# Kernel tuning notes

Hardware: AMD Instinct MI355X
Metric: run time of the kernel (lower is better)

## Reference

```python
"""Hybrid bidirectional encoder trunk: DEPTH post-norm (DeepNorm) layers.

Each layer:
  x <- LN1(alpha*x + 0.5*SwiGLU_1(x))                  (macaron half-step FFN)
  x <- LN2(alpha*x + W_o [DiffAttn(x) ; SWA_sink(x)])   (parallel head groups)
  x <- LN3(alpha*x + 0.5*SwiGLU_2(x))                  (macaron half-step FFN)
The mixer uses ONE combined input projection whose columns are split into the
differential-attention head group and the windowed GQA (with sink logits) head
group; both groups use rotary positions; outputs are concatenated over head
groups and passed through ONE output projection.

Inputs: x (BATCH, SEQ, D_MODEL) float32, positions (BATCH, SEQ) int32, weights.
Output: (BATCH, SEQ, D_MODEL).
"""
import math
import jax, jax.numpy as jnp
from jax import lax

D_MODEL = 1024
BATCH = 16
SEQ = 4096
DEPTH = 4

HEAD_DIM = 64
MIX_WIDTH = D_MODEL
DIFF_WIDTH = MIX_WIDTH // 2
DIFF_HEADS = DIFF_WIDTH // (2 * HEAD_DIM)
SWA_WIDTH = MIX_WIDTH - DIFF_WIDTH
SWA_Q_HEADS = SWA_WIDTH // HEAD_DIM
SWA_KV_HEADS = 2
SWA_GROUP = SWA_Q_HEADS // SWA_KV_HEADS
WINDOW = 128
BLOCK = 128
D_FF = ((8 * D_MODEL // 3 + 127) // 128) * 128
ROPE_THETA = 10000.0
ALPHA = (2.0 * DEPTH) ** 0.25
BETA = (8.0 * DEPTH) ** -0.25
LN_EPS = 1e-5
RMS_EPS = 1e-5

DQ = DIFF_HEADS * 2 * HEAD_DIM
DK = DIFF_HEADS * 2 * HEAD_DIM
DV = DIFF_HEADS * 2 * HEAD_DIM
SQ = SWA_Q_HEADS * HEAD_DIM
SK = SWA_KV_HEADS * HEAD_DIM
SV = SWA_KV_HEADS * HEAD_DIM
IN_COLS = DQ + DK + DV + SQ + SK + SV


def layer_norm(x, g, b):
    xf = x.astype(jnp.float32)
    mu = jnp.mean(xf, axis=-1, keepdims=True)
    var = jnp.mean(jnp.square(xf - mu), axis=-1, keepdims=True)
    y = (xf - mu) * lax.rsqrt(var + LN_EPS) * g.astype(jnp.float32) + b.astype(jnp.float32)
    return y.astype(x.dtype)


def swiglu(x, w_in, w_out):
    h = x @ w_in
    gate, up = h[..., :D_FF], h[..., D_FF:]
    return (jax.nn.silu(gate) * up) @ w_out


def rope_tables(positions):
    inv = jnp.power(ROPE_THETA, -jnp.arange(0, HEAD_DIM, 2, dtype=jnp.float32) / HEAD_DIM)
    ang = positions.astype(jnp.float32)[..., None] * inv
    ang = jnp.concatenate([ang, ang], axis=-1)[:, :, None, :]
    return jnp.cos(ang), jnp.sin(ang)


def apply_rope(t, cos, sin):
    half = HEAD_DIM // 2
    t1, t2 = t[..., :half], t[..., half:]
    rot = jnp.concatenate([-t2, t1], axis=-1)
    return (t * cos.astype(t.dtype) + rot * sin.astype(t.dtype)).astype(t.dtype)


def diff_attention(q, k, v, lam, subln_g, lambda_init):
    """Bidirectional differential attention, swept over 128-query blocks.
    q, k: (B,S,H,2,Dh) (rotary applied); v: (B,S,H,2Dh); lam: scalar."""
    B, S = q.shape[0], q.shape[1]
    nb = S // BLOCK
    scale = HEAD_DIM ** -0.5
    qb = q.reshape(B, nb, BLOCK, DIFF_HEADS, 2, HEAD_DIM).transpose(1, 0, 2, 3, 4, 5)

    def one_block(q_blk):
        s = jnp.einsum('bqhcd,bkhcd->bhcqk', q_blk, k).astype(jnp.float32) * scale
        p = jax.nn.softmax(s, axis=-1)
        a = p[:, :, 0] - lam * p[:, :, 1]
        return jnp.einsum('bhqk,bkhe->bqhe', a.astype(v.dtype), v)

    o = lax.map(one_block, qb)
    o = o.transpose(1, 0, 2, 3, 4).reshape(B, S, DIFF_HEADS, 2 * HEAD_DIM)
    of = o.astype(jnp.float32)
    of = of * lax.rsqrt(jnp.mean(jnp.square(of), axis=-1, keepdims=True) + RMS_EPS)
    of = of * subln_g.astype(jnp.float32) * (1.0 - lambda_init)
    return of.astype(v.dtype).reshape(B, S, DIFF_WIDTH)


def band_mask(S):
    nb = S // BLOCK
    qpos = jnp.arange(nb)[:, None, None] * BLOCK + jnp.arange(BLOCK)[None, :, None]
    kpos = (jnp.arange(nb)[:, None, None] - 1) * BLOCK + jnp.arange(3 * BLOCK)[None, None, :]
    return (jnp.abs(qpos - kpos) <= WINDOW) & (kpos >= 0) & (kpos < S)


def swa_sink_attention(q, k, v, sink, mask):
    """Centred sliding-window GQA (|i-j| <= WINDOW) with a per-head sink logit,
    computed in banded blocks. q: (B,S,Hq,Dh); k, v: (B,S,Hkv,Dh); sink: (Hq,)."""
    B, S = q.shape[0], q.shape[1]
    nb = S // BLOCK
    scale = HEAD_DIM ** -0.5
    qb = q.reshape(B, nb, BLOCK, SWA_KV_HEADS, SWA_GROUP, HEAD_DIM)

    def band(t):
        tp = jnp.pad(t, ((0, 0), (BLOCK, BLOCK), (0, 0), (0, 0)))
        tp = tp.reshape(B, nb + 2, BLOCK, SWA_KV_HEADS, HEAD_DIM)
        return jnp.concatenate([tp[:, :-2], tp[:, 1:-1], tp[:, 2:]], axis=2)

    kb, vb = band(k), band(v)
    s = jnp.einsum('bnqhgd,bnkhd->bnhgqk', qb, kb).astype(jnp.float32) * scale
    s = jnp.where(mask[None, :, None, None, :, :], s, -jnp.inf)
    sk = sink.astype(jnp.float32).reshape(1, 1, SWA_KV_HEADS, SWA_GROUP, 1, 1)
    m = jnp.maximum(jnp.max(s, axis=-1, keepdims=True), sk)
    e = jnp.exp(s - m)
    p = e / (jnp.sum(e, axis=-1, keepdims=True) + jnp.exp(sk - m))
    o = jnp.einsum('bnhgqk,bnkhd->bnqhgd', p.astype(v.dtype), vb)
    return o.reshape(B, S, SWA_WIDTH)


def hybrid_mixer(x, cos, sin, mask, w_in, w_out, lam_vec, subln_g, sink, lambda_init):
    B, S = x.shape[0], x.shape[1]
    h = x @ w_in
    o0 = 0
    dq = h[..., o0:o0 + DQ]; o0 += DQ
    dk = h[..., o0:o0 + DK]; o0 += DK
    dv = h[..., o0:o0 + DV]; o0 += DV
    sq = h[..., o0:o0 + SQ]; o0 += SQ
    sk = h[..., o0:o0 + SK]; o0 += SK
    sv = h[..., o0:o0 + SV]

    dq = apply_rope(dq.reshape(B, S, 2 * DIFF_HEADS, HEAD_DIM), cos, sin)
    dk = apply_rope(dk.reshape(B, S, 2 * DIFF_HEADS, HEAD_DIM), cos, sin)
    dq = dq.reshape(B, S, DIFF_HEADS, 2, HEAD_DIM)
    dk = dk.reshape(B, S, DIFF_HEADS, 2, HEAD_DIM)
    dv = dv.reshape(B, S, DIFF_HEADS, 2 * HEAD_DIM)
    lv = lam_vec.astype(jnp.float32)
    lam = jnp.exp(jnp.sum(lv[0] * lv[1])) - jnp.exp(jnp.sum(lv[2] * lv[3])) + lambda_init
    y_diff = diff_attention(dq, dk, dv, lam, subln_g, lambda_init)

    sq = apply_rope(sq.reshape(B, S, SWA_Q_HEADS, HEAD_DIM), cos, sin)
    sk = apply_rope(sk.reshape(B, S, SWA_KV_HEADS, HEAD_DIM), cos, sin)
    sv = sv.reshape(B, S, SWA_KV_HEADS, HEAD_DIM)
    y_swa = swa_sink_attention(sq, sk, sv, sink, mask)

    return jnp.concatenate([y_diff, y_swa], axis=-1) @ w_out


def setup_inputs(seed: int = 0) -> dict:
    key = jax.random.key(seed)
    ks = jax.random.split(key, 14)
    f32 = jnp.float32
    x = jax.random.normal(ks[0], (BATCH, SEQ, D_MODEL), f32)
    positions = jnp.broadcast_to(jnp.arange(SEQ, dtype=jnp.int32)[None, :], (BATCH, SEQ))
    col_scale = jnp.concatenate([
        jnp.ones((DQ + DK,), f32), jnp.full((DV,), BETA, f32),
        jnp.ones((SQ + SK,), f32), jnp.full((SV,), BETA, f32)])
    w_in = jax.random.normal(ks[1], (DEPTH, D_MODEL, IN_COLS), f32) * (D_MODEL ** -0.5) * col_scale
    w_out = jax.random.normal(ks[2], (DEPTH, MIX_WIDTH, D_MODEL), f32) * (MIX_WIDTH ** -0.5) * BETA
    diff_lambda = jax.random.normal(ks[3], (DEPTH, 4, HEAD_DIM), f32) * 0.1
    diff_subln_g = 1.0 + 0.02 * jax.random.normal(ks[4], (DEPTH, 2 * HEAD_DIM), f32)
    swa_sink = 0.5 * jax.random.normal(ks[5], (DEPTH, SWA_Q_HEADS), f32)
    ffn1_w_in = jax.random.normal(ks[6], (DEPTH, D_MODEL, 2 * D_FF), f32) * (D_MODEL ** -0.5)
    ffn1_w_out = jax.random.normal(ks[7], (DEPTH, D_FF, D_MODEL), f32) * (D_FF ** -0.5) * BETA
    ffn2_w_in = jax.random.normal(ks[8], (DEPTH, D_MODEL, 2 * D_FF), f32) * (D_MODEL ** -0.5)
    ffn2_w_out = jax.random.normal(ks[9], (DEPTH, D_FF, D_MODEL), f32) * (D_FF ** -0.5) * BETA
    ln_g = 1.0 + 0.02 * jax.random.normal(ks[10], (DEPTH, 3, D_MODEL), f32)
    ln_b = 0.02 * jax.random.normal(ks[11], (DEPTH, 3, D_MODEL), f32)
    return {"x": x, "positions": positions, "w_in": w_in, "w_out": w_out,
            "diff_lambda": diff_lambda, "diff_subln_g": diff_subln_g, "swa_sink": swa_sink,
            "ffn1_w_in": ffn1_w_in, "ffn1_w_out": ffn1_w_out,
            "ffn2_w_in": ffn2_w_in, "ffn2_w_out": ffn2_w_out,
            "ln_g": ln_g, "ln_b": ln_b}


def reference(x, positions, w_in, w_out, diff_lambda, diff_subln_g, swa_sink,
              ffn1_w_in, ffn1_w_out, ffn2_w_in, ffn2_w_out, ln_g, ln_b):
    S = x.shape[1]
    cos, sin = rope_tables(positions)
    mask = band_mask(S)
    for l in range(DEPTH):
        lambda_init = 0.8 - 0.6 * math.exp(-0.3 * l)
        x = layer_norm(ALPHA * x + 0.5 * swiglu(x, ffn1_w_in[l], ffn1_w_out[l]), ln_g[l, 0], ln_b[l, 0])
        mix = hybrid_mixer(x, cos, sin, mask, w_in[l], w_out[l], diff_lambda[l],
                           diff_subln_g[l], swa_sink[l], lambda_init)
        x = layer_norm(ALPHA * x + mix, ln_g[l, 1], ln_b[l, 1])
        x = layer_norm(ALPHA * x + 0.5 * swiglu(x, ffn2_w_in[l], ffn2_w_out[l]), ln_g[l, 2], ln_b[l, 2])
    return x
```

## Files before the change

### kernel.hip

```cpp
#include <hip/hip_runtime.h>
#include <hip/hip_cooperative_groups.h>
#include <cstdio>
#include <cstdint>
#include <cmath>
namespace cg = cooperative_groups;
namespace pg8 {
#define PG8_LAS __attribute__((address_space(3)))
typedef unsigned short bf16_t;
typedef short bf16x8 __attribute__((ext_vector_type(8)));
typedef float f32x4 __attribute__((ext_vector_type(4)));
typedef unsigned u32x4 __attribute__((ext_vector_type(4)));
constexpr int BM = 256, BK = 64, HALF = 128, HTB = HALF * BK * 2  , STAGE_BYTES = 8 * HTB, NXCD = 8, WGM = 8;

__host__ __device__ __forceinline__ int lds_byte(int r, int c) { const int st = (r >> 4) * 2 + (c >> 5), rr = r & 15, cc = c & 31, ob = rr * 64 + cc * 2; return st * 1024 + (ob ^ (((ob >> 9) & 1) << 5)); }
__host__ __device__ __forceinline__ void stage_rc(int b, int& R, int& C) { const int st = b / 1024, sb = b % 1024, swz = sb ^ (((sb >> 9) & 1) << 5); R = (st >> 1) * 16 + swz / 64; C = (st & 1) * 32 + (swz % 64) / 2; }
__host__ __device__ __forceinline__ int perm32(int rho) { const int n = rho >> 4, i = rho & 15; return 8 * (i >> 2) + 4 * n + (i & 3); }

struct Unit { int pm, pn; };
struct Gemm { const bf16_t* A; const bf16_t* Bt; int M, N, K; };

struct StaticOrder {
    int nM, nN, nwg, G, c;
    __host__ __device__ void init(int M, int N, int G_, int c_) { nM = M / BM; nN = N / BM; nwg = nM * nN; G = G_; c = c_; }
    __host__ __device__ bool next(int i, Unit& u) const {
        const long L = (long)i * G + c; if (L >= nwg) return false;
        int wgid = (int)L; { const int q = nwg / NXCD, r = nwg % NXCD, xcd = wgid % NXCD, off = wgid / NXCD; wgid = (xcd < r ? xcd * (q + 1) : r * (q + 1) + (xcd - r) * q) + off; }
        const int nig = WGM * nN, gid = wgid / nig, fm = gid * WGM, gsz = (nM - fm) < WGM ? (nM - fm) : WGM;
        u.pm = fm + ((wgid % nig) % gsz); u.pn = (wgid % nig) / gsz; return true;
    }
    __device__ __forceinline__ void a_ready(const Unit&) const {}
    __device__ __forceinline__ void done(const Unit&) const {}
};

typedef float f32x2_t __attribute__((ext_vector_type(2))); typedef __bf16 bf16x2_t __attribute__((ext_vector_type(2)));
__device__ __forceinline__ unsigned cvtpk(float lo, float hi) { f32x2_t v = {lo, hi}; bf16x2_t b = __builtin_convertvector(v, bf16x2_t); return __builtin_bit_cast(unsigned, b); }
__device__ __forceinline__ float silu_f(float g) { return g * __builtin_amdgcn_rcpf(1.0f + __builtin_amdgcn_exp2f(-1.4426950408889634f * g)); }

struct EpiSwiGLU {
    static constexpr bool PERM = true, AFTER_DRAIN = false;
    bf16_t* H; int ldh;
    __device__ __forceinline__ void operator()(const f32x4 (&acc)[2][2][4][2], const Unit& u, int wr, int wc, int fr, int fq) const {
        const int row0 = u.pm * BM + wr * 64 + fr, col0 = u.pn * HALF + wc * 32 + 8 * fq;
#pragma unroll
        for (int ai = 0; ai < 2; ++ai)
#pragma unroll
            for (int m = 0; m < 4; ++m) {
                const f32x4 g0 = acc[ai][0][m][0], g1 = acc[ai][0][m][1], u0 = acc[ai][1][m][0], u1 = acc[ai][1][m][1];
                u32x4 w;
                w.x = cvtpk(silu_f(g0[0]) * u0[0], silu_f(g0[1]) * u0[1]); w.y = cvtpk(silu_f(g0[2]) * u0[2], silu_f(g0[3]) * u0[3]);
                w.z = cvtpk(silu_f(g1[0]) * u1[0], silu_f(g1[1]) * u1[1]); w.w = cvtpk(silu_f(g1[2]) * u1[2], silu_f(g1[3]) * u1[3]);
                *(u32x4*)(H + (size_t)(row0 + ai * HALF + m * 16) * ldh + col0) = w;
                if (m & 1) asm volatile("" ::: "memory");
            }
    }
};
struct EpiRes {
    static constexpr bool PERM = true, AFTER_DRAIN = false;
    const float* xin; float* yout; float alpha, s;
    __device__ __forceinline__ void operator()(const f32x4 (&acc)[2][2][4][2], const Unit& u, int wr, int wc, int fr, int fq) const {
        const int row0 = u.pm * BM + wr * 64 + fr, col0 = u.pn * BM + wc * 32 + 8 * fq;
#pragma unroll
        for (int ai = 0; ai < 2; ++ai)
#pragma unroll
            for (int m = 0; m < 4; ++m) {
                const size_t off = (size_t)(row0 + ai * HALF + m * 16) * 1024 + col0;
                const f32x4 x00 = *(const f32x4*)(xin + off), x01 = *(const f32x4*)(xin + off + 4), x10 = *(const f32x4*)(xin + off + HALF), x11 = *(const f32x4*)(xin + off + HALF + 4);
                *(f32x4*)(yout + off) = x00 * alpha + acc[ai][0][m][0] * s; *(f32x4*)(yout + off + 4) = x01 * alpha + acc[ai][0][m][1] * s;
                *(f32x4*)(yout + off + HALF) = x10 * alpha + acc[ai][1][m][0] * s; *(f32x4*)(yout + off + HALF + 4) = x11 * alpha + acc[ai][1][m][1] * s;
                if (m & 1) asm volatile("" ::: "memory");
            }
    }
};
struct EpiQKV {
    static constexpr bool PERM = true, AFTER_DRAIN = false;
    bf16_t* O; const float* rope; float qscale;
    __device__ __forceinline__ void operator()(const f32x4 (&acc)[2][2][4][2], const Unit& u, int wr, int wc, int fr, int fq) const {
        const int pn = u.pn, row0 = u.pm * BM + wr * 64 + fr, col0 = pn * BM + wc * 32 + 8 * fq, i0 = 16 * (wc & 1) + 4 * fq;
        const bool anyrope = (pn != 4 && pn != 5);
        const float sc = (pn < 2 || pn == 6 || pn == 7) ? qscale : 1.0f;
#pragma unroll
        for (int ai = 0; ai < 2; ++ai)
#pragma unroll
            for (int m = 0; m < 4; ++m) {
                const int row = row0 + ai * HALF + m * 16;
                f32x4 cs = (f32x4){1.f, 1.f, 1.f, 1.f}, sn = (f32x4){0.f, 0.f, 0.f, 0.f};
                if (anyrope) { cs = *(const f32x4*)(rope + (size_t)row * 64 + i0); sn = *(const f32x4*)(rope + (size_t)row * 64 + 32 + i0); }
#pragma unroll
                for (int bj = 0; bj < 2; ++bj) {
                    const bool rp = anyrope && !(pn == 8 && bj == 1);
                    f32x4 v0 = acc[ai][bj][m][0], v1 = acc[ai][bj][m][1];
                    if (rp) {
                        const f32x4 a0 = v0, a1 = v1;
                        v0[0] = a0[0] * cs[0] - a0[1] * sn[0]; v0[1] = a0[1] * cs[0] + a0[0] * sn[0];
                        v0[2] = a0[2] * cs[1] - a0[3] * sn[1]; v0[3] = a0[3] * cs[1] + a0[2] * sn[1];
                        v1[0] = a1[0] * cs[2] - a1[1] * sn[2]; v1[1] = a1[1] * cs[2] + a1[0] * sn[2];
                        v1[2] = a1[2] * cs[3] - a1[3] * sn[3]; v1[3] = a1[3] * cs[3] + a1[2] * sn[3];
                    }
                    v0 = v0 * sc; v1 = v1 * sc;
                    u32x4 w; w.x = cvtpk(v0[0], v0[1]); w.y = cvtpk(v0[2], v0[3]); w.z = cvtpk(v1[0], v1[1]); w.w = cvtpk(v1[2], v1[3]);
                    *(u32x4*)(O + (size_t)row * 2304 + col0 + bj * HALF) = w;
                }
            }
    }
};

template <class Epi, class Sched, bool ALIGN_EPI = false, bool SP2 = false>
__device__ __forceinline__ void gemm_phase(PG8_LAS unsigned char* lds, const Gemm g, const Sched& S, const Epi& E) {
    int tid_ = threadIdx.x; asm volatile("" : "+v"(tid_));
    const int tid = tid_, wid = __builtin_amdgcn_readfirstlane(tid >> 6), lane = tid & 63, wr = wid >> 2, wc = wid & 3, fr = lane & 15, fq = lane >> 4;
    const int K = g.K, nt = K / BK;
    unsigned voffA[2], voffB[2];
#pragma unroll
    for (int i = 0; i < 2; ++i) { int R, C; stage_rc(tid * 16 + i * 8192, R, C); const int Rb = Epi::PERM ? ((R & ~31) + perm32(R & 31)) : R;
        voffA[i] = (unsigned)(R * K + C) * 2u; voffB[i] = (unsigned)(Rb * K + C) * 2u; }
    const size_t kstep = (size_t)(BK * 2);
    const size_t hstep = (size_t)HALF * K * 2;
    const size_t tstep = 2 * hstep;
    const unsigned ldsw = (unsigned)wid * 1024u;
    const int aoff = lds_byte(wr * 64 + fr, fq * 8), boff = lds_byte(wc * 32 + fr, fq * 8);
#define PG8_SA(b, h) (((b) * 2 + (h)) * HTB)
#define PG8_SB(b, h) ((4 + (b) * 2 + (h)) * HTB)
#define PG8_STAGE(bufoff, gbase, voff) do { _Pragma("unroll") for (int _i = 0; _i < 2; ++_i) \
        __builtin_amdgcn_global_load_lds((const unsigned*)((const char*)(gbase) + (voff)[_i]), (PG8_LAS unsigned*)(lds + (bufoff) + ldsw + _i * 8192), 16, 0, 0); } while (0)
#define PG8_LDA(dst, b, h) do { _Pragma("unroll") for (int m = 0; m < 4; ++m) _Pragma("unroll") for (int k = 0; k < 2; ++k) dst[m][k] = *(const PG8_LAS bf16x8*)(lds + PG8_SA(b, h) + aoff + m * 2048 + k * 1024); } while (0)
#define PG8_LDB(dst, b, h) do { _Pragma("unroll") for (int n = 0; n < 2; ++n) _Pragma("unroll") for (int k = 0; k < 2; ++k) dst[n][k] = *(const PG8_LAS bf16x8*)(lds + PG8_SB(b, h) + boff + n * 2048 + k * 1024); } while (0)
#define PG8_MMA(ai, bj, At, Bt) do { __builtin_amdgcn_s_setprio(1); _Pragma("unroll") for (int m = 0; m < 4; ++m) _Pragma("unroll") for (int n = 0; n < 2; ++n) _Pragma("unroll") for (int k = 0; k < 2; ++k) \
        acc[ai][bj][m][n] = __builtin_amdgcn_mfma_f32_16x16x32_bf16(Bt[n][k], At[m][k], acc[ai][bj][m][n], 0, 0, 0); __builtin_amdgcn_s_setprio(0); } while (0)
#define PG8_WAIT_V(n) asm volatile("s_waitcnt vmcnt(" #n ")" ::: "memory")
#define PG8_WAIT_L(n) asm volatile("s_waitcnt lgkmcnt(" #n ")" ::: "memory")
#define PG8_BAR __builtin_amdgcn_s_barrier()
#define PG8_SCHED __builtin_amdgcn_sched_barrier(0)
    Unit cur, nxt; int ui = 0;
    if (!S.next(0, cur)) return;
    f32x4 acc[2][2][4][2];
#pragma unroll
    for (int a = 0; a < 2; ++a)
#pragma unroll
        for (int b = 0; b < 2; ++b)
#pragma unroll
            for (int m = 0; m < 4; ++m)
#pragma unroll
                for (int n = 0; n < 2; ++n) acc[a][b][m][n] = (f32x4){0.f, 0.f, 0.f, 0.f};
    bf16x8 At[4][2], B0[2][2], B1[2][2];
    const char* cA = (const char*)g.A + (size_t)cur.pm * tstep; const char* cB = (const char*)g.Bt + (size_t)cur.pn * tstep;
    S.a_ready(cur);
    if constexpr (SP2) {
        PG8_STAGE(PG8_SB(0, 0), cB, voffB); PG8_STAGE(PG8_SB(0, 1), cB + hstep, voffB); PG8_STAGE(PG8_SA(0, 0), cA, voffA); PG8_STAGE(PG8_SA(0, 1), cA + hstep, voffA);
        if (wr == 1) PG8_BAR;
        PG8_WAIT_V(2); PG8_BAR;
        PG8_STAGE(PG8_SB(1, 0), cB + kstep, voffB); PG8_STAGE(PG8_SA(1, 0), cA + kstep, voffA); PG8_STAGE(PG8_SB(1, 1), cB + hstep + kstep, voffB);
        PG8_WAIT_V(6); PG8_BAR;
    } else {
        PG8_STAGE(PG8_SB(0, 0), cB, voffB); PG8_STAGE(PG8_SA(0, 0), cA, voffA); PG8_STAGE(PG8_SB(0, 1), cB + hstep, voffB); PG8_STAGE(PG8_SA(0, 1), cA + hstep, voffA);
        if (wr == 1) PG8_BAR;
        PG8_WAIT_V(4); PG8_BAR;
        PG8_STAGE(PG8_SB(1, 0), cB + kstep, voffB); PG8_STAGE(PG8_SA(1, 0), cA + kstep, voffA); PG8_STAGE(PG8_SB(1, 1), cB + hstep + kstep, voffB);
        PG8_WAIT_V(6); PG8_BAR;
    }
    for (;;) {
        const bool has_next = S.next(ui + 1, nxt);
        const char* nA = has_next ? (const char*)g.A + (size_t)nxt.pm * tstep : cA; const char* nB = has_next ? (const char*)g.Bt + (size_t)nxt.pn * tstep : cB;
        for (int t = 0; t < nt; t += 2) {
            const bool last = (t == nt - 2);
            const char* a1 = cA + (size_t)(t + 1) * kstep;
            const char* a2 = last ? nA : cA + (size_t)(t + 2) * kstep; const char* b2 = last ? nB : cB + (size_t)(t + 2) * kstep;
            const char* a3 = a2 + kstep; const char* b3 = b2 + kstep;
            if (last && has_next) S.a_ready(nxt);
            if constexpr (SP2) {
            PG8_LDB(B0, 0, 0); PG8_LDB(B1, 0, 1); PG8_SCHED; PG8_LDA(At, 0, 0); PG8_STAGE(PG8_SA(1, 1), a1 + hstep, voffA);
            PG8_WAIT_V(8); PG8_WAIT_L(0); PG8_BAR; PG8_MMA(0, 0, At, B0); PG8_MMA(0, 1, At, B1); PG8_BAR; PG8_SCHED;
            PG8_LDA(At, 0, 1); PG8_STAGE(PG8_SB(0, 0), b2, voffB); PG8_STAGE(PG8_SB(0, 1), b2 + hstep, voffB); PG8_STAGE(PG8_SA(0, 0), a2, voffA);
            PG8_WAIT_V(8); PG8_WAIT_L(0); PG8_BAR; PG8_MMA(1, 0, At, B0); PG8_MMA(1, 1, At, B1); PG8_BAR; PG8_SCHED;
            PG8_LDB(B0, 1, 0); PG8_LDB(B1, 1, 1); PG8_SCHED; PG8_LDA(At, 1, 0); PG8_STAGE(PG8_SA(0, 1), a2 + hstep, voffA);
            PG8_WAIT_V(8); PG8_WAIT_L(0); PG8_BAR; PG8_MMA(0, 0, At, B0); PG8_MMA(0, 1, At, B1); PG8_BAR; PG8_SCHED;
            PG8_LDA(At, 1, 1); PG8_STAGE(PG8_SB(1, 0), b3, voffB); PG8_STAGE(PG8_SB(1, 1), b3 + hstep, voffB); PG8_STAGE(PG8_SA(1, 0), a3, voffA);
            PG8_WAIT_V(8); PG8_WAIT_L(0); PG8_BAR; PG8_MMA(1, 0, At, B0); PG8_MMA(1, 1, At, B1); PG8_BAR; PG8_SCHED;
            } else {
            PG8_LDB(B0, 0, 0); PG8_SCHED; PG8_LDA(At, 0, 0); PG8_STAGE(PG8_SA(1, 1), a1 + hstep, voffA);
            PG8_WAIT_L(8); PG8_BAR; PG8_WAIT_L(0); PG8_MMA(0, 0, At, B0); PG8_BAR; PG8_SCHED;
            PG8_LDB(B1, 0, 1); PG8_STAGE(PG8_SB(0, 0), b2, voffB);
            PG8_BAR; PG8_WAIT_L(0); PG8_MMA(0, 1, At, B1); PG8_BAR;
            PG8_LDA(At, 0, 1); PG8_STAGE(PG8_SA(0, 0), a2, voffA);
            PG8_BAR; PG8_WAIT_L(0); PG8_MMA(1, 0, At, B0); PG8_BAR; PG8_SCHED;
            PG8_STAGE(PG8_SB(0, 1), b2 + hstep, voffB);
            PG8_WAIT_V(6); PG8_BAR; PG8_MMA(1, 1, At, B1); PG8_BAR;
            PG8_LDB(B0, 1, 0); PG8_SCHED; PG8_LDA(At, 1, 0); PG8_STAGE(PG8_SA(0, 1), a2 + hstep, voffA);
            PG8_WAIT_L(8); PG8_BAR; PG8_WAIT_L(0); PG8_MMA(0, 0, At, B0); PG8_BAR; PG8_SCHED;
            PG8_LDB(B1, 1, 1); PG8_STAGE(PG8_SB(1, 0), b3, voffB);
            PG8_BAR; PG8_WAIT_L(0); PG8_MMA(0, 1, At, B1); PG8_BAR;
            PG8_LDA(At, 1, 1); PG8_STAGE(PG8_SA(1, 0), a3, voffA);
            PG8_BAR; PG8_WAIT_L(0); PG8_MMA(1, 0, At, B0); PG8_BAR; PG8_SCHED;
            PG8_STAGE(PG8_SB(1, 1), b3 + hstep, voffB);
            PG8_WAIT_V(6); PG8_BAR; PG8_MMA(1, 1, At, B1); PG8_BAR;
            }
        }
        if constexpr (ALIGN_EPI) { if (wr == 0) PG8_BAR; }
        if constexpr (!Epi::AFTER_DRAIN) { E(acc, cur, wr, wc, fr, fq); S.done(cur); }
        if (!has_next) break;
#pragma unroll
        for (int a = 0; a < 2; ++a)
#pragma unroll
            for (int b = 0; b < 2; ++b)
#pragma unroll
                for (int m = 0; m < 4; ++m)
#pragma unroll
                    for (int n = 0; n < 2; ++n) acc[a][b][m][n] = (f32x4){0.f, 0.f, 0.f, 0.f};
        cur = nxt; cA = nA; cB = nB; ++ui;
        if constexpr (ALIGN_EPI) { if (wr == 1) PG8_BAR; }
    }
    PG8_WAIT_V(0);
    if constexpr (!ALIGN_EPI) { if (wr == 0) PG8_BAR; }
    PG8_BAR;
    if constexpr (Epi::AFTER_DRAIN) { E.fused(acc, cur, wr, wc, fr, fq, lds, wid, lane); S.done(cur); }
#undef PG8_SA
#undef PG8_SB
#undef PG8_STAGE
#undef PG8_LDA
#undef PG8_LDB
#undef PG8_MMA
#undef PG8_WAIT_V
#undef PG8_WAIT_L
#undef PG8_BAR
#undef PG8_SCHED
}
}

namespace att {
using pg8::bf16_t; using pg8::bf16x8; using pg8::f32x4; using pg8::u32x4; using pg8::cvtpk;
#define ALDS __attribute__((address_space(3)))
typedef float f32x16 __attribute__((ext_vector_type(16)));
typedef short s16x4 __attribute__((ext_vector_type(4)));
typedef unsigned u32x2 __attribute__((ext_vector_type(2)));
constexpr int PITCH = 2304;
constexpr float THR = 8.0f;
__device__ __forceinline__ void glds16(const void* gsrc, unsigned lds_dst) { unsigned keep;
    asm volatile("s_mov_b32 %0, m0\n\ts_mov_b32 m0, %2\n\ts_nop 0\n\tglobal_load_lds_dwordx4 %1, off\n\ts_mov_b32 m0, %0" : "=&s"(keep) : "v"(gsrc), "s"(lds_dst) : "memory"); }
__device__ __forceinline__ unsigned rfl(unsigned v) { return (unsigned)__builtin_amdgcn_readfirstlane((int)v); }
__device__ __forceinline__ int pi23(int x) { return (x & ~12) | ((x & 4) << 1) | ((x & 8) >> 1); }
__device__ __forceinline__ s16x4 vtr(const ALDS unsigned char* p) { return __builtin_bit_cast(s16x4, __builtin_amdgcn_ds_read_tr16_b64_v4i16((ALDS s16x4*)p)); }
__device__ __forceinline__ float halfswap_max(float v) { auto rr = __builtin_amdgcn_permlane32_swap(__float_as_uint(v), __float_as_uint(v), false, false); return fmaxf(__uint_as_float(rr[0]), __uint_as_float(rr[1])); }
__device__ __forceinline__ float halfswap_sum(float v) { auto rr = __builtin_amdgcn_permlane32_swap(__float_as_uint(v), __float_as_uint(v), false, false); return __uint_as_float(rr[0]) + __uint_as_float(rr[1]); }

template <int DV, bool BAND>
__device__ __forceinline__ float attn_core(ALDS unsigned char* ring, const int wid, const int lane,
                                           const bf16_t* Qw, const bf16_t* ksrc, const bf16_t* vsrc, const int koff,
                                           const int t0, const int t1, const int tq, const int qpos, const float m_init, float l, f32x16 (&o)[DV / 32]) {
    constexpr int NDB = DV / 32, SLOT = (DV == 128) ? 32768 : 16384, VOFF = (DV == 128) ? 16384 : 8192, ROWB = DV * 2, NP = (DV == 128) ? 4 : 2;
    const int r32 = lane & 31, hi = lane >> 5;
    const unsigned ring_a = (unsigned)(uintptr_t)ring;
    bf16x8 qr[4];
#pragma unroll
    for (int d0 = 0; d0 < 4; ++d0) qr[d0] = *(const bf16x8*)(Qw + (size_t)r32 * PITCH + d0 * 16 + hi * 8);
#define ATT_ISSUE(t_, so_) do { const size_t go_ = (size_t)(t_) * (64 * PITCH); const unsigned d_ = ring_a + (unsigned)(so_) + (unsigned)wid * 1024u; \
        glds16(ksrc + go_, rfl(d_)); \
        if (DV == 128) { glds16(ksrc + go_ + 64, rfl(d_ + 8192u)); glds16(vsrc + go_, rfl(ring_a + (unsigned)(so_) + (unsigned)VOFF + (unsigned)wid * 2048u)); \
                         glds16(vsrc + go_ + 4 * PITCH, rfl(ring_a + (unsigned)(so_) + (unsigned)VOFF + (unsigned)wid * 2048u + 1024u)); } \
        else { glds16(vsrc + go_, rfl(d_ + (unsigned)VOFF)); } } while (0)
    ATT_ISSUE(t0, 0);
    { const int tn = (t0 + 1 < t1) ? t0 + 1 : t1 - 1; ATT_ISSUE(tn, SLOT); }
    const int g = (lane >> 4) & 1, q4 = (lane & 15) >> 2, p = lane & 3, sw = (DV == 128) ? q4 : (q4 >> 1);
    int va[NDB];
#pragma unroll
    for (int db = 0; db < NDB; ++db) va[db] = VOFF + (8 * hi + q4) * ROWB + ((db ^ sw) << 6) + (2 * g + (p >> 1)) * 16 + 8 * (p & 1);
    const int ka = koff + hi * 1024 + r32 * 16;
    float m = m_init;
    f32x16 negm;
#pragma unroll
    for (int r = 0; r < 16; ++r) negm[r] = -m;
#pragma unroll
    for (int db = 0; db < NDB; ++db)
#pragma unroll
        for (int r = 0; r < 16; ++r) o[db][r] = 0.f;
    int s_cur = 0, s_n2 = 2 * SLOT;
    for (int t = t0; t < t1; ++t) {
        asm volatile("s_waitcnt vmcnt(%0)" :: "n"(NP) : "memory");
        asm volatile("s_waitcnt lgkmcnt(0)\n\ts_barrier" ::: "memory");
        { const int tn = (t + 2 < t1) ? t + 2 : t1 - 1; ATT_ISSUE(tn, s_n2); }
        const ALDS unsigned char* sb = ring + s_cur;
        f32x16 p0 = negm, p1 = negm;
#pragma unroll
        for (int d0 = 0; d0 < 4; ++d0) {
            const bf16x8 k0 = *(const ALDS bf16x8*)(sb + ka + d0 * 2048), k1 = *(const ALDS bf16x8*)(sb + ka + d0 * 2048 + 512);
            p0 = __builtin_amdgcn_mfma_f32_32x32x16_bf16(k0, qr[d0], p0, 0, 0, 0);
            p1 = __builtin_amdgcn_mfma_f32_32x32x16_bf16(k1, qr[d0], p1, 0, 0, 0);
        }
        if (BAND) {
            if (t == tq - 2 || t == tq + 2) {
                const int rel0 = t * 64 + 8 * hi - qpos;
#pragma unroll
                for (int r = 0; r < 16; ++r) { const int rel = rel0 + 16 * (r >> 3) + (r & 7);
                    if (rel < -128 || rel > 128) p0[r] = -INFINITY;
                    if (rel + 32 < -128 || rel + 32 > 128) p1[r] = -INFINITY; }
            }
        }
        float mx = fmaxf(p0[0], p1[0]);
#pragma unroll
        for (int r = 1; r < 16; ++r) mx = fmaxf(fmaxf(mx, p0[r]), p1[r]);
        mx = halfswap_max(mx);
        const bool first = (!BAND) && (t == t0);
        const float dl = first ? mx : ((mx > THR) ? mx : 0.f);
        if (__any(dl != 0.f)) {
            m += dl;
#pragma unroll
            for (int r = 0; r < 16; ++r) { p0[r] -= dl; p1[r] -= dl; negm[r] = -m; }
            const float f = first ? 1.f : __builtin_amdgcn_exp2f(-dl);
            l *= f;
#pragma unroll
            for (int db = 0; db < NDB; ++db)
#pragma unroll
                for (int r = 0; r < 16; ++r) o[db][r] *= f;
        }
        float s0 = 0.f, s1 = 0.f;
#pragma unroll
        for (int r = 0; r < 16; ++r) { p0[r] = __builtin_amdgcn_exp2f(p0[r]); p1[r] = __builtin_amdgcn_exp2f(p1[r]); s0 += p0[r]; s1 += p1[r]; }
        l += s0 + s1;
        bf16x8 pf[4];
        { u32x4 w;
          w.x = cvtpk(p0[0], p0[1]); w.y = cvtpk(p0[2], p0[3]); w.z = cvtpk(p0[4], p0[5]); w.w = cvtpk(p0[6], p0[7]); pf[0] = __builtin_bit_cast(bf16x8, w);
          w.x = cvtpk(p0[8], p0[9]); w.y = cvtpk(p0[10], p0[11]); w.z = cvtpk(p0[12], p0[13]); w.w = cvtpk(p0[14], p0[15]); pf[1] = __builtin_bit_cast(bf16x8, w);
          w.x = cvtpk(p1[0], p1[1]); w.y = cvtpk(p1[2], p1[3]); w.z = cvtpk(p1[4], p1[5]); w.w = cvtpk(p1[6], p1[7]); pf[2] = __builtin_bit_cast(bf16x8, w);
          w.x = cvtpk(p1[8], p1[9]); w.y = cvtpk(p1[10], p1[11]); w.z = cvtpk(p1[12], p1[13]); w.w = cvtpk(p1[14], p1[15]); pf[3] = __builtin_bit_cast(bf16x8, w); }
#pragma unroll
        for (int db = 0; db < NDB; ++db)
#pragma unroll
            for (int ks = 0; ks < 4; ++ks) {
                const s16x4 lo = vtr(sb + va[db] + ks * (16 * ROWB)), hh = vtr(sb + va[db] + ks * (16 * ROWB) + 4 * ROWB);
                const bf16x8 vf = (bf16x8){lo[0], lo[1], lo[2], lo[3], hh[0], hh[1], hh[2], hh[3]};
                o[db] = __builtin_amdgcn_mfma_f32_32x32x16_bf16(vf, pf[ks], o[db], 0, 0, 0);
            }
        s_cur = (s_cur == 2 * SLOT) ? 0 : s_cur + SLOT; s_n2 = (s_n2 == 2 * SLOT) ? 0 : s_n2 + SLOT;
    }
    asm volatile("s_waitcnt vmcnt(0) lgkmcnt(0)\n\ts_barrier" ::: "memory");
#undef ATT_ISSUE
    return l;
}

__device__ __forceinline__ void diff_unit(ALDS unsigned char* ring, const int wid, int lane, const bf16_t* qkv, bf16_t* ymix, const int u, const float lam, const float post, const float* subg) {
    asm volatile("" : "+v"(lane));
    const int bh = u >> 5, qb = u & 31, b = bh >> 2, h = bh & 3, comp = wid >> 2, wq = wid & 3, r32 = lane & 31, hi = lane >> 5;
    const size_t rowbase = (size_t)b * 4096;
    const int q0 = qb * 128 + wq * 32;
    const bf16_t* Qw = qkv + (rowbase + q0) * PITCH + h * 128 + comp * 64;
    const bf16_t* ksrc = qkv + (rowbase + pi23(lane)) * PITCH + 512 + h * 128 + wid * 8;
    const bf16_t* vsrc = qkv + (rowbase + 8 * wid + (lane >> 4)) * PITCH + 1024 + h * 128 + (((lane & 15) ^ ((lane >> 4) << 2)) * 8);
    f32x16 o[4];
    float l = attn_core<128, false>(ring, wid, lane, Qw, ksrc, vsrc, comp * 8192, 0, 64, 0, 0, 0.f, 0.f, o);
    l = halfswap_sum(l);
    const float inv = 1.0f / l;
    ALDS f32x4* X = (ALDS f32x4*)ring + (size_t)wq * (16 * 64);
    if (comp == 1) {
#pragma unroll
        for (int db = 0; db < 4; ++db)
#pragma unroll
            for (int rq = 0; rq < 4; ++rq) X[(db * 4 + rq) * 64 + lane] = (f32x4){o[db][4 * rq] * inv, o[db][4 * rq + 1] * inv, o[db][4 * rq + 2] * inv, o[db][4 * rq + 3] * inv};
    }
    asm volatile("s_waitcnt lgkmcnt(0)\n\ts_barrier" ::: "memory");
    if (comp == 0) {
        float ss = 0.f;
#pragma unroll
        for (int db = 0; db < 4; ++db)
#pragma unroll
            for (int rq = 0; rq < 4; ++rq) { const f32x4 o2 = X[(db * 4 + rq) * 64 + lane];
#pragma unroll
                for (int e = 0; e < 4; ++e) { const float d = o[db][4 * rq + e] * inv - lam * o2[e]; o[db][4 * rq + e] = d; ss += d * d; } }
        ss = halfswap_sum(ss);
        const float rs = rsqrtf(ss * (1.0f / 128.0f) + 1e-5f) * post;
        bf16_t* orow = ymix + (rowbase + q0 + r32) * 1024 + h * 128 + 4 * hi;
#pragma unroll
        for (int db = 0; db < 4; ++db)
#pragma unroll
            for (int rq = 0; rq < 4; ++rq) { const f32x4 gv = *(const f32x4*)(subg + 32 * db + 8 * rq + 4 * hi);
                u32x2 w; w.x = cvtpk(o[db][4 * rq] * rs * gv[0], o[db][4 * rq + 1] * rs * gv[1]); w.y = cvtpk(o[db][4 * rq + 2] * rs * gv[2], o[db][4 * rq + 3] * rs * gv[3]);
                *(u32x2*)(orow + 32 * db + 8 * rq) = w; }
    }
    asm volatile("s_waitcnt lgkmcnt(0)\n\ts_barrier" ::: "memory");
}

__device__ __forceinline__ void swa_unit(ALDS unsigned char* ring, const int wid, int lane, const bf16_t* qkv, bf16_t* ymix, const int u, const float* sink) {
    asm volatile("" : "+v"(lane));
    const int bkv = u >> 6, qblk = u & 63, b = bkv >> 1, kvh = bkv & 1, head = kvh * 4 + (wid >> 1), r32 = lane & 31, hi = lane >> 5;
    const size_t rowbase = (size_t)b * 4096;
    const int q0 = qblk * 64 + (wid & 1) * 32;
    const bf16_t* Qw = qkv + (rowbase + q0) * PITCH + 1536 + head * 64;
    const bf16_t* ksrc = qkv + (rowbase + pi23(lane)) * PITCH + 2048 + kvh * 64 + wid * 8;
    const bf16_t* vsrc = qkv + (rowbase + 8 * wid + (lane >> 3)) * PITCH + 2176 + kvh * 64 + (((lane & 7) ^ (((lane >> 4) & 1) << 2)) * 8);
    const int t0 = (qblk - 2 > 0) ? qblk - 2 : 0, t1 = ((qblk + 2 < 63) ? qblk + 2 : 63) + 1;
    f32x16 o[2];
    float l = attn_core<64, true>(ring, wid, lane, Qw, ksrc, vsrc, 0, t0, t1, qblk, q0 + r32, sink[head] * 1.4426950408889634f, (hi == 0) ? 1.0f : 0.0f, o);
    l = halfswap_sum(l);
    const float inv = 1.0f / l;
    bf16_t* orow = ymix + (rowbase + q0 + r32) * 1024 + 512 + head * 64 + 4 * hi;
#pragma unroll
    for (int db = 0; db < 2; ++db)
#pragma unroll
        for (int rq = 0; rq < 4; ++rq) { u32x2 w; w.x = cvtpk(o[db][4 * rq] * inv, o[db][4 * rq + 1] * inv); w.y = cvtpk(o[db][4 * rq + 2] * inv, o[db][4 * rq + 3] * inv);
            *(u32x2*)(orow + 32 * db + 8 * rq) = w; }
}
}

constexpr int NWAVES = 8;
constexpr int M = 65536, D = 1024, FF = 2816, NIN = 2304, SEQ = 4096, DEPTH = 4;
constexpr size_t MiB = 1u << 20;
constexpr size_t W1_OFF = 0, W1_B = (size_t)2 * FF * D * 2, W2_OFF = W1_OFF + W1_B, W2_B = (size_t)D * FF * 2, WIN_OFF = W2_OFF + W2_B, WIN_B = (size_t)NIN * D * 2,
                 WO_OFF = WIN_OFF + WIN_B, WO_B = (size_t)D * D * 2, W3_OFF = WO_OFF + WO_B, W4_OFF = W3_OFF + W1_B, WL_STRIDE = W4_OFF + W2_B;
constexpr size_t WS_W = 0, WS_ROPE = 160 * MiB, WS_XB = 176 * MiB, WS_H = 304 * MiB, WS_YM = 656 * MiB, WS_END = 784 * MiB;
static_assert(WL_STRIDE * DEPTH <= WS_ROPE && WS_ROPE + (size_t)M * 64 * 4 <= WS_XB && WS_XB + (size_t)M * D * 2 <= WS_H && WS_H + (size_t)M * FF * 2 <= WS_YM && WS_YM + (size_t)M * D * 2 <= WS_END, "d_ws map");
constexpr int LDS_BYTES = 147456;
constexpr float ALPHA = 1.681792830507429f;
constexpr float QSCALE = 0.125f * 1.4426950408889634f;

typedef unsigned short bf16;
typedef float f32x4 __attribute__((ext_vector_type(4)));
typedef unsigned v4u __attribute__((ext_vector_type(4)));
typedef unsigned v2u __attribute__((ext_vector_type(2)));
using pg8::cvtpk;

struct Args { const float* in[13]; float* out; unsigned char* ws; float inv[32]; float lam_init[4]; };

__device__ __forceinline__ float wave_sum(float v) {
#pragma unroll
    for (int o = 1; o < 64; o <<= 1) v += __shfl_xor(v, o);
    return v;
}
__device__ __forceinline__ int src_col(int type, int n) {
    if (type == 1) { const int pn = n >> 8, w = n & 255; return (w < 128) ? (128 * pn + w) : (FF + 128 * pn + (w - 128)); }
    if (type == 2) { const bool rp = (n < 1024) || (n >= 1536 && n < 2176); return rp ? ((n & ~63) + ((n & 63) >> 1) + 32 * (n & 1)) : n; }
    return n;
}
__device__ __forceinline__ void transpose_item(const float* W, int K, int N, int type, bf16* WT, ALDS float* scr, int item, int lane) {
    const int nblk = N / 32, kb = item / nblk, nb = item % nblk, k0 = 64 * kb, n0 = 32 * nb;
    const int sc = src_col(type, n0 + (lane & 31));
#pragma unroll 8
    for (int i = 0; i < 32; ++i) { const int kk = 2 * i + (lane >> 5); scr[kk * 33 + (lane & 31)] = W[(size_t)(k0 + kk) * N + sc]; }
    asm volatile("s_waitcnt lgkmcnt(0)" ::: "memory");
    const int c = lane & 7;
#pragma unroll
    for (int j = 0; j < 4; ++j) { const int n = (lane >> 3) + 8 * j; const ALDS float* s = scr + (8 * c) * 33 + n;
        v4u o; o.x = cvtpk(s[0 * 33], s[1 * 33]); o.y = cvtpk(s[2 * 33], s[3 * 33]); o.z = cvtpk(s[4 * 33], s[5 * 33]); o.w = cvtpk(s[6 * 33], s[7 * 33]);
        *(v4u*)(WT + (size_t)(n0 + n) * K + k0 + 8 * c) = o; }
    asm volatile("s_waitcnt lgkmcnt(0)" ::: "memory");
}
__device__ __forceinline__ void sincos_f32angle(float ang, float& c, float& s) {
    const double a = (double)ang, k = __builtin_rint(a * 0.63661977236758134308);
    double r = __builtin_fma(-k, 1.57079632679489655800e+00, a); r = __builtin_fma(-k, 6.12323399573676603587e-17, r);
    const double r2 = r * r;
    double sp = -1.0 / 1307674368000.0; sp = sp * r2 + 1.0 / 6227020800.0; sp = sp * r2 - 1.0 / 39916800.0; sp = sp * r2 + 1.0 / 362880.0; sp = sp * r2 - 1.0 / 5040.0; sp = sp * r2 + 1.0 / 120.0; sp = sp * r2 - 1.0 / 6.0;
    const double sn = r + r * r2 * sp;
    double cp = 1.0 / 20922789888000.0; cp = cp * r2 - 1.0 / 87178291200.0; cp = cp * r2 + 1.0 / 479001600.0; cp = cp * r2 - 1.0 / 3628800.0; cp = cp * r2 + 1.0 / 40320.0; cp = cp * r2 - 1.0 / 720.0; cp = cp * r2 + 1.0 / 24.0; cp = cp * r2 - 0.5;
    const double cn = 1.0 + r2 * cp;
    const int q = ((int)k) & 3;
    const double cc = (q == 0) ? cn : (q == 1) ? -sn : (q == 2) ? -cn : sn;
    const double ss = (q == 0) ? sn : (q == 1) ? cn : (q == 2) ? -sn : -cn;
    c = (float)cc; s = (float)ss;
}
__device__ __forceinline__ void ln_row(const float* xrow, const float* g, const float* bta, float* orow, bf16* brow, int lane) {
    asm volatile("" : "+v"(lane));
    const f32x4* xr = (const f32x4*)xrow + lane;
    f32x4 v[4]; float s = 0.f;
#pragma unroll
    for (int j = 0; j < 4; ++j) { v[j] = xr[64 * j]; s += (v[j][0] + v[j][1]) + (v[j][2] + v[j][3]); }
    const float mean = wave_sum(s) * (1.f / D); float s2 = 0.f;
#pragma unroll
    for (int j = 0; j < 4; ++j) { v[j] = v[j] - mean; s2 += (v[j][0] * v[j][0] + v[j][1] * v[j][1]) + (v[j][2] * v[j][2] + v[j][3] * v[j][3]); }
    const float rstd = 1.0f / sqrtf(wave_sum(s2) * (1.f / D) + 1e-5f);
#pragma unroll
    for (int j = 0; j < 4; ++j) { const f32x4 gg = *((const f32x4*)g + lane + 64 * j), bb = *((const f32x4*)bta + lane + 64 * j);
        const f32x4 y = v[j] * rstd * gg + bb;
        *((f32x4*)orow + lane + 64 * j) = y;
        v2u w; w.x = cvtpk(y[0], y[1]); w.y = cvtpk(y[2], y[3]); *((v2u*)brow + lane + 64 * j) = w; }
}

__global__ void __launch_bounds__(NWAVES * 64, 2) fwd_megakernel(Args args) {
    extern __shared__ __attribute__((aligned(16))) unsigned char lds_raw[];
    cg::grid_group grid = cg::this_grid();
    ALDS unsigned char* lds = (ALDS unsigned char*)lds_raw;
    const int tid = threadIdx.x, lane = tid & 63, wave = __builtin_amdgcn_readfirstlane(tid >> 6);
    const int G = gridDim.x, bx = blockIdx.x, vcu = (G % 8 == 0) ? (bx % 8) * (G / 8) + bx / 8 : bx;
    unsigned char* ws = args.ws;
    const float* x_in = args.in[0]; const int* positions = (const int*)args.in[1];
    float* out = args.out;
    bf16* XB = (bf16*)(ws + WS_XB); bf16* HB = (bf16*)(ws + WS_H); bf16* QKV = (bf16*)(ws + WS_H); bf16* YM = (bf16*)(ws + WS_YM);
    float* ROPE = (float*)(ws + WS_ROPE);
    const int gw = vcu * NWAVES + wave, NGW = G * NWAVES;

    {
        ALDS float* scr = (ALDS float*)(lds + wave * 16384);
        constexpr int I1 = (D / 64) * (2 * FF / 32), I2 = (FF / 64) * (D / 32), I3 = (D / 64) * (NIN / 32), I4 = (D / 64) * (D / 32), IL = 2 * I1 + 2 * I2 + I3 + I4;
        for (int it = gw; it < IL * DEPTH; it += NGW) {
            const int l = it / IL; int r = it % IL;
            unsigned char* wl = ws + WS_W + (size_t)l * WL_STRIDE;
            if (r < I1) { transpose_item(args.in[7] + (size_t)l * D * 2 * FF, D, 2 * FF, 1, (bf16*)(wl + W1_OFF), scr, r, lane); continue; } r -= I1;
            if (r < I2) { transpose_item(args.in[8] + (size_t)l * FF * D, FF, D, 0, (bf16*)(wl + W2_OFF), scr, r, lane); continue; } r -= I2;
            if (r < I3) { transpose_item(args.in[2] + (size_t)l * D * NIN, D, NIN, 2, (bf16*)(wl + WIN_OFF), scr, r, lane); continue; } r -= I3;
            if (r < I4) { transpose_item(args.in[3] + (size_t)l * D * D, D, D, 0, (bf16*)(wl + WO_OFF), scr, r, lane); continue; } r -= I4;
            if (r < I1) { transpose_item(args.in[9] + (size_t)l * D * 2 * FF, D, 2 * FF, 1, (bf16*)(wl + W3_OFF), scr, r, lane); continue; } r -= I1;
            transpose_item(args.in[10] + (size_t)l * FF * D, FF, D, 0, (bf16*)(wl + W4_OFF), scr, r, lane);
        }
        const size_t gt = (size_t)vcu * (NWAVES * 64) + tid, GT = (size_t)G * NWAVES * 64;
        for (size_t i = gt; i < (size_t)M * D / 4; i += GT) { const f32x4 v = *((const f32x4*)x_in + i); v2u w; w.x = cvtpk(v[0], v[1]); w.y = cvtpk(v[2], v[3]); *((v2u*)XB + i) = w; }
        for (size_t i = gt; i < (size_t)M * 32; i += GT) { const int row = (int)(i >> 5), k = (int)(i & 31); float c, s; sincos_f32angle((float)positions[row] * args.inv[k], c, s);
            ROPE[(size_t)row * 64 + k] = c; ROPE[(size_t)row * 64 + 32 + k] = s; }
    }
    grid.sync();

    for (int l = 0; l < DEPTH; ++l) {
        unsigned char* wl = ws + WS_W + (size_t)l * WL_STRIDE;
        const float* lng = args.in[11] + (size_t)l * 3 * D; const float* lnb = args.in[12] + (size_t)l * 3 * D;
#ifndef NO_G1
        { pg8::Gemm g{XB, (const bf16*)(wl + W1_OFF), M, 2 * FF, D}; pg8::StaticOrder S; S.init(M, 2 * FF, G, bx); pg8::EpiSwiGLU E{HB, FF};
          pg8::gemm_phase<pg8::EpiSwiGLU, pg8::StaticOrder, true, true>(lds, g, S, E); }
#endif
        grid.sync();
#ifndef NO_G2
        { pg8::Gemm g{HB, (const bf16*)(wl + W2_OFF), M, D, FF}; pg8::StaticOrder S; S.init(M, D, G, bx); pg8::EpiRes E{(l == 0) ? x_in : (const float*)out, out, ALPHA, 0.5f};
          pg8::gemm_phase<pg8::EpiRes, pg8::StaticOrder, true, true>(lds, g, S, E); }
#endif
        grid.sync();
        for (int m = gw; m < M; m += NGW) ln_row(out + (size_t)m * D, lng, lnb, out + (size_t)m * D, XB + (size_t)m * D, lane);
        grid.sync();
#ifndef NO_G3
        { pg8::Gemm g{XB, (const bf16*)(wl + WIN_OFF), M, NIN, D}; pg8::StaticOrder S; S.init(M, NIN, G, bx); pg8::EpiQKV E{QKV, ROPE, QSCALE};
          pg8::gemm_phase<pg8::EpiQKV, pg8::StaticOrder, true, true>(lds, g, S, E); }
#endif
        grid.sync();
        {
            const float* lv = args.in[4] + (size_t)l * 256;
            const float a1 = wave_sum(lv[lane] * lv[64 + lane]), a2 = wave_sum(lv[128 + lane] * lv[192 + lane]);
            const float lam_init = args.lam_init[l], lam = expf(a1) - expf(a2) + lam_init;
            const float* subg = args.in[5] + (size_t)l * 128; const float* sink = args.in[6] + (size_t)l * 8;
#ifndef NO_DIFF
            for (int u = vcu; u < 2048; u += G) att::diff_unit(lds, wave, lane, QKV, YM, u, lam, 1.0f - lam_init, subg);
#endif
#ifndef NO_SWA
            for (int u = vcu; u < 2048; u += G) att::swa_unit(lds, wave, lane, QKV, YM, u, sink);
#endif
        }
        grid.sync();
#ifndef NO_G2
        { pg8::Gemm g{YM, (const bf16*)(wl + WO_OFF), M, D, D}; pg8::StaticOrder S; S.init(M, D, G, bx); pg8::EpiRes E{out, out, ALPHA, 1.0f};
          pg8::gemm_phase<pg8::EpiRes, pg8::StaticOrder, true, true>(lds, g, S, E); }
#endif
        grid.sync();
        for (int m = gw; m < M; m += NGW) ln_row(out + (size_t)m * D, lng + D, lnb + D, out + (size_t)m * D, XB + (size_t)m * D, lane);
        grid.sync();
#ifndef NO_G1
        { pg8::Gemm g{XB, (const bf16*)(wl + W3_OFF), M, 2 * FF, D}; pg8::StaticOrder S; S.init(M, 2 * FF, G, bx); pg8::EpiSwiGLU E{HB, FF};
          pg8::gemm_phase<pg8::EpiSwiGLU, pg8::StaticOrder, true, true>(lds, g, S, E); }
#endif
        grid.sync();
#ifndef NO_G2
        { pg8::Gemm g{HB, (const bf16*)(wl + W4_OFF), M, D, FF}; pg8::StaticOrder S; S.init(M, D, G, bx); pg8::EpiRes E{out, out, ALPHA, 0.5f};
          pg8::gemm_phase<pg8::EpiRes, pg8::StaticOrder, true, true>(lds, g, S, E); }
#endif
        grid.sync();
        for (int m = gw; m < M; m += NGW) ln_row(out + (size_t)m * D, lng + 2 * D, lnb + 2 * D, out + (size_t)m * D, XB + (size_t)m * D, lane);
        if (l + 1 < DEPTH) grid.sync();
    }
}

extern "C" void kernel_launch(void* const* d_in, const int* in_sizes, int n_in, void* d_out, int out_size, void* d_ws, size_t ws_size, hipStream_t stream) {
    static int grid = 0;
    if (grid == 0) {
        if (n_in != 13 || in_sizes[0] != M * D || out_size != M * D || ws_size < WS_END) { fprintf(stderr, "kernel_launch: unexpected shapes (n_in %d, in0 %d, out %d, ws %zu); nothing launched\n", n_in, n_in > 0 ? in_sizes[0] : -1, out_size, ws_size); grid = -1; return; }
        int dev = 0, cus = 0, per_cu = 0;
        if (hipGetDevice(&dev) != hipSuccess || hipDeviceGetAttribute(&cus, hipDeviceAttributeMultiprocessorCount, dev) != hipSuccess) { grid = -1; return; }
        if (hipFuncSetAttribute((const void*)fwd_megakernel, hipFuncAttributeMaxDynamicSharedMemorySize, LDS_BYTES) != hipSuccess) { fprintf(stderr, "kernel_launch: hipFuncSetAttribute failed\n"); grid = -1; return; }
        if (hipOccupancyMaxActiveBlocksPerMultiprocessor(&per_cu, (const void*)fwd_megakernel, NWAVES * 64, LDS_BYTES) != hipSuccess || per_cu < 1) { fprintf(stderr, "kernel_launch: occupancy query gives %d\n", per_cu); per_cu = 1; }
        (void)hipGetLastError();
        grid = cus * 1;
    }
    if (grid < 0) return;
    Args a{};
    for (int i = 0; i < 13; ++i) a.in[i] = (const float*)d_in[i];
    a.out = (float*)d_out; a.ws = (unsigned char*)d_ws;
    for (int i = 0; i < 32; ++i) a.inv[i] = (float)pow(10000.0, -(double)(2 * i) / 64.0);
    for (int l = 0; l < 4; ++l) a.lam_init[l] = (float)(0.8 - 0.6 * exp(-0.3 * (double)l));
    void* kargs[] = {&a};
    const hipError_t e = hipLaunchCooperativeKernel((const void*)fwd_megakernel, dim3(grid), dim3(NWAVES * 64), kargs, LDS_BYTES, stream);
    if (e != hipSuccess) fprintf(stderr, "kernel_launch: cooperative launch failed: %s (grid %d)\n", hipGetErrorString(e), grid);
}
```

Baseline: 17.36 ms.

## Fold LayerNorm into GEMM epilogues via row statistics and gamma-folded weights

Removes the separate LayerNorm passes and their grid syncs. The residual epilogue now accumulates per-row sum and sum-of-squares with atomics and writes the un-normalized bf16 activations. The following GEMM's epilogue applies the normalization algebraically, using gamma folded into the weights at prologue time plus precomputed column sums and bias projections. It also prefetches K and V fragments from LDS in attention ahead of the MFMAs and adds repeat macros for profiling. The risks are precision loss from E[x^2]-mu^2 variance and bf16 unnormalized inputs, plus extra atomic traffic.

```diff
diff --git a/kernel.hip b/kernel.hip
--- a/kernel.hip
+++ b/kernel.hip
@@ -36,65 +36,104 @@
 __device__ __forceinline__ unsigned cvtpk(float lo, float hi) { f32x2_t v = {lo, hi}; bf16x2_t b = __builtin_convertvector(v, bf16x2_t); return __builtin_bit_cast(unsigned, b); }
 __device__ __forceinline__ float silu_f(float g) { return g * __builtin_amdgcn_rcpf(1.0f + __builtin_amdgcn_exp2f(-1.4426950408889634f * g)); }
 
+typedef float f32x2v __attribute__((ext_vector_type(2)));
+struct RowLN {
+    const float* st; const float* cs; const float* bw;
+    __device__ __forceinline__ void row(int r, float& a, float& c) const {
+        if (st) { const f32x2v s = *(const f32x2v*)(st + 2 * (size_t)r); const float mu = s.x * (1.0f / 1024.0f), var = s.y * (1.0f / 1024.0f) - mu * mu; a = rsqrtf(var + 1e-5f); c = -a * mu; }
+        else { a = 1.0f; c = 0.0f; }
+    }
+};
 struct EpiSwiGLU {
     static constexpr bool PERM = true, AFTER_DRAIN = false;
-    bf16_t* H; int ldh;
+    bf16_t* H; int ldh; RowLN ln;
     __device__ __forceinline__ void operator()(const f32x4 (&acc)[2][2][4][2], const Unit& u, int wr, int wc, int fr, int fq) const {
-        const int row0 = u.pm * BM + wr * 64 + fr, col0 = u.pn * HALF + wc * 32 + 8 * fq;
+        const int row0 = u.pm * BM + wr * 64 + fr, col0 = u.pn * HALF + wc * 32 + 8 * fq, wrow0 = u.pn * BM + wc * 32 + 8 * fq;
+        f32x4 cs[2][2], bw[2][2];
+#pragma unroll
+        for (int bj = 0; bj < 2; ++bj)
+#pragma unroll
+            for (int n = 0; n < 2; ++n) { const f32x4 z = (f32x4){0.f, 0.f, 0.f, 0.f}; cs[bj][n] = ln.st ? *(const f32x4*)(ln.cs + wrow0 + bj * HALF + 4 * n) : z; bw[bj][n] = ln.st ? *(const f32x4*)(ln.bw + wrow0 + bj * HALF + 4 * n) : z; }
 #pragma unroll
         for (int ai = 0; ai < 2; ++ai)
 #pragma unroll
             for (int m = 0; m < 4; ++m) {
-                const f32x4 g0 = acc[ai][0][m][0], g1 = acc[ai][0][m][1], u0 = acc[ai][1][m][0], u1 = acc[ai][1][m][1];
+                const int row = row0 + ai * HALF + m * 16; float a, c; ln.row(row, a, c);
+                const f32x4 g0 = acc[ai][0][m][0] * a + cs[0][0] * c + bw[0][0], g1 = acc[ai][0][m][1] * a + cs[0][1] * c + bw[0][1];
+                const f32x4 u0 = acc[ai][1][m][0] * a + cs[1][0] * c + bw[1][0], u1 = acc[ai][1][m][1] * a + cs[1][1] * c + bw[1][1];
                 u32x4 w;
                 w.x = cvtpk(silu_f(g0[0]) * u0[0], silu_f(g0[1]) * u0[1]); w.y = cvtpk(silu_f(g0[2]) * u0[2], silu_f(g0[3]) * u0[3]);
                 w.z = cvtpk(silu_f(g1[0]) * u1[0], silu_f(g1[1]) * u1[1]); w.w = cvtpk(silu_f(g1[2]) * u1[2], silu_f(g1[3]) * u1[3]);
-                *(u32x4*)(H + (size_t)(row0 + ai * HALF + m * 16) * ldh + col0) = w;
+                *(u32x4*)(H + (size_t)row * ldh + col0) = w;
                 if (m & 1) asm volatile("" ::: "memory");
             }
     }
 };
 struct EpiRes {
     static constexpr bool PERM = true, AFTER_DRAIN = false;
-    const float* xin; float* yout; float alpha, s;
+    const float* yprev; float* yout; bf16_t* yb; const float* st; const float* g; const float* b; float* st_new; float alpha, s;
     __device__ __forceinline__ void operator()(const f32x4 (&acc)[2][2][4][2], const Unit& u, int wr, int wc, int fr, int fq) const {
         const int row0 = u.pm * BM + wr * 64 + fr, col0 = u.pn * BM + wc * 32 + 8 * fq;
+        f32x4 gv[2][2], bv[2][2];
+#pragma unroll
+        for (int bj = 0; bj < 2; ++bj)
+#pragma unroll
+            for (int n = 0; n < 2; ++n) { gv[bj][n] = st ? *(const f32x4*)(g + col0 + bj * HALF + 4 * n) : (f32x4){1.f, 1.f, 1.f, 1.f}; bv[bj][n] = st ? *(const f32x4*)(b + col0 + bj * HALF + 4 * n) : (f32x4){0.f, 0.f, 0.f, 0.f}; }
 #pragma unroll
         for (int ai = 0; ai < 2; ++ai)
 #pragma unroll
             for (int m = 0; m < 4; ++m) {
-                const size_t off = (size_t)(row0 + ai * HALF + m * 16) * 1024 + col0;
-                const f32x4 x00 = *(const f32x4*)(xin + off), x01 = *(const f32x4*)(xin + off + 4), x10 = *(const f32x4*)(xin + off + HALF), x11 = *(const f32x4*)(xin + off + HALF + 4);
-                *(f32x4*)(yout + off) = x00 * alpha + acc[ai][0][m][0] * s; *(f32x4*)(yout + off + 4) = x01 * alpha + acc[ai][0][m][1] * s;
-                *(f32x4*)(yout + off + HALF) = x10 * alpha + acc[ai][1][m][0] * s; *(f32x4*)(yout + off + HALF + 4) = x11 * alpha + acc[ai][1][m][1] * s;
+                const int row = row0 + ai * HALF + m * 16; const size_t off = (size_t)row * 1024 + col0;
+                float a = 1.0f, mu = 0.0f;
+                if (st) { const f32x2v sv = *(const f32x2v*)(st + 2 * (size_t)row); mu = sv.x * (1.0f / 1024.0f); a = rsqrtf(sv.y * (1.0f / 1024.0f) - mu * mu + 1e-5f); }
+                float s1 = 0.f, s2 = 0.f;
+#pragma unroll
+                for (int bj = 0; bj < 2; ++bj) {
+                    f32x4 y[2];
+#pragma unroll
+                    for (int n = 0; n < 2; ++n) { const f32x4 yp = *(const f32x4*)(yprev + off + bj * HALF + 4 * n);
+                        const f32x4 x = (yp - mu) * a * gv[bj][n] + bv[bj][n];
+                        y[n] = x * alpha + acc[ai][bj][m][n] * s;
+                        *(f32x4*)(yout + off + bj * HALF + 4 * n) = y[n];
+                        s1 += (y[n][0] + y[n][1]) + (y[n][2] + y[n][3]); s2 += (y[n][0] * y[n][0] + y[n][1] * y[n][1]) + (y[n][2] * y[n][2] + y[n][3] * y[n][3]); }
+                    u32x4 w; w.x = cvtpk(y[0][0], y[0][1]); w.y = cvtpk(y[0][2], y[0][3]); w.z = cvtpk(y[1][0], y[1][1]); w.w = cvtpk(y[1][2], y[1][3]);
+                    *(u32x4*)(yb + off + bj * HALF) = w;
+                }
+                s1 += __shfl_xor(s1, 16); s1 += __shfl_xor(s1, 32); s2 += __shfl_xor(s2, 16); s2 += __shfl_xor(s2, 32);
+                if (fq == 0) { atomicAdd(st_new + 2 * (size_t)row, s1); atomicAdd(st_new + 2 * (size_t)row + 1, s2); }
                 if (m & 1) asm volatile("" ::: "memory");
             }
     }
 };
 struct EpiQKV {
     static constexpr bool PERM = true, AFTER_DRAIN = false;
-    bf16_t* O; const float* rope; float qscale;
+    bf16_t* O; const float* rope; float qscale; RowLN ln;
     __device__ __forceinline__ void operator()(const f32x4 (&acc)[2][2][4][2], const Unit& u, int wr, int wc, int fr, int fq) const {
         const int pn = u.pn, row0 = u.pm * BM + wr * 64 + fr, col0 = pn * BM + wc * 32 + 8 * fq, i0 = 16 * (wc & 1) + 4 * fq;
         const bool anyrope = (pn != 4 && pn != 5);
         const float sc = (pn < 2 || pn == 6 || pn == 7) ? qscale : 1.0f;
+        f32x4 cs[2][2], bw[2][2];
+#pragma unroll
+        for (int bj = 0; bj < 2; ++bj)
+#pragma unroll
+            for (int n = 0; n < 2; ++n) { cs[bj][n] = *(const f32x4*)(ln.cs + col0 + bj * HALF + 4 * n); bw[bj][n] = *(const f32x4*)(ln.bw + col0 + bj * HALF + 4 * n); }
 #pragma unroll
         for (int ai = 0; ai < 2; ++ai)
 #pragma unroll
             for (int m = 0; m < 4; ++m) {
-                const int row = row0 + ai * HALF + m * 16;
-                f32x4 cs = (f32x4){1.f, 1.f, 1.f, 1.f}, sn = (f32x4){0.f, 0.f, 0.f, 0.f};
-                if (anyrope) { cs = *(const f32x4*)(rope + (size_t)row * 64 + i0); sn = *(const f32x4*)(rope + (size_t)row * 64 + 32 + i0); }
+                const int row = row0 + ai * HALF + m * 16; float a, c; ln.row(row, a, c);
+                f32x4 cs4 = (f32x4){1.f, 1.f, 1.f, 1.f}, sn = (f32x4){0.f, 0.f, 0.f, 0.f};
+                if (anyrope) { cs4 = *(const f32x4*)(rope + (size_t)row * 64 + i0); sn = *(const f32x4*)(rope + (size_t)row * 64 + 32 + i0); }
 #pragma unroll
                 for (int bj = 0; bj < 2; ++bj) {
                     const bool rp = anyrope && !(pn == 8 && bj == 1);
-                    f32x4 v0 = acc[ai][bj][m][0], v1 = acc[ai][bj][m][1];
+                    f32x4 v0 = acc[ai][bj][m][0] * a + cs[bj][0] * c + bw[bj][0], v1 = acc[ai][bj][m][1] * a + cs[bj][1] * c + bw[bj][1];
                     if (rp) {
                         const f32x4 a0 = v0, a1 = v1;
-                        v0[0] = a0[0] * cs[0] - a0[1] * sn[0]; v0[1] = a0[1] * cs[0] + a0[0] * sn[0];
-                        v0[2] = a0[2] * cs[1] - a0[3] * sn[1]; v0[3] = a0[3] * cs[1] + a0[2] * sn[1];
-                        v1[0] = a1[0] * cs[2] - a1[1] * sn[2]; v1[1] = a1[1] * cs[2] + a1[0] * sn[2];
-                        v1[2] = a1[2] * cs[3] - a1[3] * sn[3]; v1[3] = a1[3] * cs[3] + a1[2] * sn[3];
+                        v0[0] = a0[0] * cs4[0] - a0[1] * sn[0]; v0[1] = a0[1] * cs4[0] + a0[0] * sn[0];
+                        v0[2] = a0[2] * cs4[1] - a0[3] * sn[1]; v0[3] = a0[3] * cs4[1] + a0[2] * sn[1];
+                        v1[0] = a1[0] * cs4[2] - a1[1] * sn[2]; v1[1] = a1[1] * cs4[2] + a1[0] * sn[2];
+                        v1[2] = a1[2] * cs4[3] - a1[3] * sn[3]; v1[3] = a1[3] * cs4[3] + a1[2] * sn[3];
                     }
                     v0 = v0 * sc; v1 = v1 * sc;
                     u32x4 w; w.x = cvtpk(v0[0], v0[1]); w.y = cvtpk(v0[2], v0[3]); w.z = cvtpk(v1[0], v1[1]); w.w = cvtpk(v1[2], v1[3]);
@@ -278,11 +317,17 @@
         { const int tn = (t + 2 < t1) ? t + 2 : t1 - 1; ATT_ISSUE(tn, s_n2); }
         const ALDS unsigned char* sb = ring + s_cur;
         f32x16 p0 = negm, p1 = negm;
+        bf16x8 kf[8];
+#pragma unroll
+        for (int d0 = 0; d0 < 4; ++d0) { kf[2 * d0] = *(const ALDS bf16x8*)(sb + ka + d0 * 2048); kf[2 * d0 + 1] = *(const ALDS bf16x8*)(sb + ka + d0 * 2048 + 512); }
+        s16x4 vlo[2][4], vhh[2][4];
+#pragma unroll
+        for (int ks = 0; ks < 4; ++ks) { vlo[0][ks] = vtr(sb + va[0] + ks * (16 * ROWB)); vhh[0][ks] = vtr(sb + va[0] + ks * (16 * ROWB) + 4 * ROWB); }
+        __builtin_amdgcn_sched_barrier(0);
 #pragma unroll
         for (int d0 = 0; d0 < 4; ++d0) {
-            const bf16x8 k0 = *(const ALDS bf16x8*)(sb + ka + d0 * 2048), k1 = *(const ALDS bf16x8*)(sb + ka + d0 * 2048 + 512);
-            p0 = __builtin_amdgcn_mfma_f32_32x32x16_bf16(k0, qr[d0], p0, 0, 0, 0);
-            p1 = __builtin_amdgcn_mfma_f32_32x32x16_bf16(k1, qr[d0], p1, 0, 0, 0);
+            p0 = __builtin_amdgcn_mfma_f32_32x32x16_bf16(kf[2 * d0], qr[d0], p0, 0, 0, 0);
+            p1 = __builtin_amdgcn_mfma_f32_32x32x16_bf16(kf[2 * d0 + 1], qr[d0], p1, 0, 0, 0);
         }
         if (BAND) {
             if (t == tq - 2 || t == tq + 2) {
@@ -321,13 +366,19 @@
           w.x = cvtpk(p1[0], p1[1]); w.y = cvtpk(p1[2], p1[3]); w.z = cvtpk(p1[4], p1[5]); w.w = cvtpk(p1[6], p1[7]); pf[2] = __builtin_bit_cast(bf16x8, w);
           w.x = cvtpk(p1[8], p1[9]); w.y = cvtpk(p1[10], p1[11]); w.z = cvtpk(p1[12], p1[13]); w.w = cvtpk(p1[14], p1[15]); pf[3] = __builtin_bit_cast(bf16x8, w); }
 #pragma unroll
-        for (int db = 0; db < NDB; ++db)
+        for (int db = 0; db < NDB; ++db) {
+            if (db + 1 < NDB) {
+#pragma unroll
+                for (int ks = 0; ks < 4; ++ks) { vlo[(db + 1) & 1][ks] = vtr(sb + va[db + 1] + ks * (16 * ROWB)); vhh[(db + 1) & 1][ks] = vtr(sb + va[db + 1] + ks * (16 * ROWB) + 4 * ROWB); }
+            }
+            __builtin_amdgcn_sched_barrier(0);
 #pragma unroll
             for (int ks = 0; ks < 4; ++ks) {
-                const s16x4 lo = vtr(sb + va[db] + ks * (16 * ROWB)), hh = vtr(sb + va[db] + ks * (16 * ROWB) + 4 * ROWB);
+                const s16x4 lo = vlo[db & 1][ks], hh = vhh[db & 1][ks];
                 const bf16x8 vf = (bf16x8){lo[0], lo[1], lo[2], lo[3], hh[0], hh[1], hh[2], hh[3]};
                 o[db] = __builtin_amdgcn_mfma_f32_32x32x16_bf16(vf, pf[ks], o[db], 0, 0, 0);
             }
+        }
         s_cur = (s_cur == 2 * SLOT) ? 0 : s_cur + SLOT; s_n2 = (s_n2 == 2 * SLOT) ? 0 : s_n2 + SLOT;
     }
     asm volatile("s_waitcnt vmcnt(0) lgkmcnt(0)\n\ts_barrier" ::: "memory");
@@ -398,12 +449,29 @@
 }
 }
 
+#ifndef REP_ATT
+#define REP_ATT 1
+#endif
+#ifndef REP_G1
+#define REP_G1 1
+#endif
+#ifndef REP_SYNC
+#define REP_SYNC 1
+#endif
+#ifndef REP_LN
+#define REP_LN 1
+#endif
+#ifndef REP_PRO
+#define REP_PRO 1
+#endif
 constexpr int NWAVES = 8;
 constexpr int M = 65536, D = 1024, FF = 2816, NIN = 2304, SEQ = 4096, DEPTH = 4;
 constexpr size_t MiB = 1u << 20;
 constexpr size_t W1_OFF = 0, W1_B = (size_t)2 * FF * D * 2, W2_OFF = W1_OFF + W1_B, W2_B = (size_t)D * FF * 2, WIN_OFF = W2_OFF + W2_B, WIN_B = (size_t)NIN * D * 2,
                  WO_OFF = WIN_OFF + WIN_B, WO_B = (size_t)D * D * 2, W3_OFF = WO_OFF + WO_B, W4_OFF = W3_OFF + W1_B, WL_STRIDE = W4_OFF + W2_B;
-constexpr size_t WS_W = 0, WS_ROPE = 160 * MiB, WS_XB = 176 * MiB, WS_H = 304 * MiB, WS_YM = 656 * MiB, WS_END = 784 * MiB;
+constexpr size_t WS_W = 0, WS_ROPE = 160 * MiB, WS_XB = 176 * MiB, WS_H = 304 * MiB, WS_YM = 656 * MiB, WS_CSBW = 784 * MiB, WS_ST = 785 * MiB, WS_END = 786 * MiB;
+constexpr int CSBW_N = 2 * FF;
+static_assert((size_t)DEPTH * 3 * 2 * CSBW_N * 4 <= MiB && (size_t)2 * M * 2 * 4 <= MiB, "aux map");
 static_assert(WL_STRIDE * DEPTH <= WS_ROPE && WS_ROPE + (size_t)M * 64 * 4 <= WS_XB && WS_XB + (size_t)M * D * 2 <= WS_H && WS_H + (size_t)M * FF * 2 <= WS_YM && WS_YM + (size_t)M * D * 2 <= WS_END, "d_ws map");
 constexpr int LDS_BYTES = 147456;
 constexpr float ALPHA = 1.681792830507429f;
@@ -427,11 +495,11 @@
     if (type == 2) { const bool rp = (n < 1024) || (n >= 1536 && n < 2176); return rp ? ((n & ~63) + ((n & 63) >> 1) + 32 * (n & 1)) : n; }
     return n;
 }
-__device__ __forceinline__ void transpose_item(const float* W, int K, int N, int type, bf16* WT, ALDS float* scr, int item, int lane) {
+__device__ __forceinline__ void transpose_item(const float* W, int K, int N, int type, const float* gk, bf16* WT, ALDS float* scr, int item, int lane) {
     const int nblk = N / 32, kb = item / nblk, nb = item % nblk, k0 = 64 * kb, n0 = 32 * nb;
     const int sc = src_col(type, n0 + (lane & 31));
 #pragma unroll 8
-    for (int i = 0; i < 32; ++i) { const int kk = 2 * i + (lane >> 5); scr[kk * 33 + (lane & 31)] = W[(size_t)(k0 + kk) * N + sc]; }
+    for (int i = 0; i < 32; ++i) { const int kk = 2 * i + (lane >> 5); scr[kk * 33 + (lane & 31)] = W[(size_t)(k0 + kk) * N + sc] * (gk ? gk[k0 + kk] : 1.0f); }
     asm volatile("s_waitcnt lgkmcnt(0)" ::: "memory");
     const int c = lane & 7;
 #pragma unroll
@@ -473,6 +541,7 @@
 __global__ void __launch_bounds__(NWAVES * 64, 2) fwd_megakernel(Args args) {
     extern __shared__ __attribute__((aligned(16))) unsigned char lds_raw[];
     cg::grid_group grid = cg::this_grid();
+#define GSYNC() do { for (int rs_ = 0; rs_ < REP_SYNC; ++rs_) grid.sync(); } while (0)
     ALDS unsigned char* lds = (ALDS unsigned char*)lds_raw;
     const int tid = threadIdx.x, lane = tid & 63, wave = __builtin_amdgcn_readfirstlane(tid >> 6);
     const int G = gridDim.x, bx = blockIdx.x, vcu = (G % 8 == 0) ? (bx % 8) * (G / 8) + bx / 8 : bx;
@@ -480,82 +549,106 @@
     const float* x_in = args.in[0]; const int* positions = (const int*)args.in[1];
     float* out = args.out;
     bf16* XB = (bf16*)(ws + WS_XB); bf16* HB = (bf16*)(ws + WS_H); bf16* QKV = (bf16*)(ws + WS_H); bf16* YM = (bf16*)(ws + WS_YM);
-    float* ROPE = (float*)(ws + WS_ROPE);
+    float* ROPE = (float*)(ws + WS_ROPE); float* CSBW = (float*)(ws + WS_CSBW); float* ST = (float*)(ws + WS_ST);
     const int gw = vcu * NWAVES + wave, NGW = G * NWAVES;
 
-    {
+    for (int rep = 0; rep < REP_PRO; ++rep) {
         ALDS float* scr = (ALDS float*)(lds + wave * 16384);
         constexpr int I1 = (D / 64) * (2 * FF / 32), I2 = (FF / 64) * (D / 32), I3 = (D / 64) * (NIN / 32), I4 = (D / 64) * (D / 32), IL = 2 * I1 + 2 * I2 + I3 + I4;
         for (int it = gw; it < IL * DEPTH; it += NGW) {
             const int l = it / IL; int r = it % IL;
             unsigned char* wl = ws + WS_W + (size_t)l * WL_STRIDE;
-            if (r < I1) { transpose_item(args.in[7] + (size_t)l * D * 2 * FF, D, 2 * FF, 1, (bf16*)(wl + W1_OFF), scr, r, lane); continue; } r -= I1;
-            if (r < I2) { transpose_item(args.in[8] + (size_t)l * FF * D, FF, D, 0, (bf16*)(wl + W2_OFF), scr, r, lane); continue; } r -= I2;
-            if (r < I3) { transpose_item(args.in[2] + (size_t)l * D * NIN, D, NIN, 2, (bf16*)(wl + WIN_OFF), scr, r, lane); continue; } r -= I3;
-            if (r < I4) { transpose_item(args.in[3] + (size_t)l * D * D, D, D, 0, (bf16*)(wl + WO_OFF), scr, r, lane); continue; } r -= I4;
-            if (r < I1) { transpose_item(args.in[9] + (size_t)l * D * 2 * FF, D, 2 * FF, 1, (bf16*)(wl + W3_OFF), scr, r, lane); continue; } r -= I1;
-            transpose_item(args.in[10] + (size_t)l * FF * D, FF, D, 0, (bf16*)(wl + W4_OFF), scr, r, lane);
+            if (r < I1) { transpose_item(args.in[7] + (size_t)l * D * 2 * FF, D, 2 * FF, 1, (l > 0) ? args.in[11] + (size_t)((l - 1) * 3 + 2) * D : nullptr, (bf16*)(wl + W1_OFF), scr, r, lane); continue; } r -= I1;
+            if (r < I2) { transpose_item(args.in[8] + (size_t)l * FF * D, FF, D, 0, nullptr, (bf16*)(wl + W2_OFF), scr, r, lane); continue; } r -= I2;
+            if (r < I3) { transpose_item(args.in[2] + (size_t)l * D * NIN, D, NIN, 2, args.in[11] + (size_t)(l * 3) * D, (bf16*)(wl + WIN_OFF), scr, r, lane); continue; } r -= I3;
+            if (r < I4) { transpose_item(args.in[3] + (size_t)l * D * D, D, D, 0, nullptr, (bf16*)(wl + WO_OFF), scr, r, lane); continue; } r -= I4;
+            if (r < I1) { transpose_item(args.in[9] + (size_t)l * D * 2 * FF, D, 2 * FF, 1, args.in[11] + (size_t)(l * 3 + 1) * D, (bf16*)(wl + W3_OFF), scr, r, lane); continue; } r -= I1;
+            transpose_item(args.in[10] + (size_t)l * FF * D, FF, D, 0, nullptr, (bf16*)(wl + W4_OFF), scr, r, lane);
         }
         const size_t gt = (size_t)vcu * (NWAVES * 64) + tid, GT = (size_t)G * NWAVES * 64;
         for (size_t i = gt; i < (size_t)M * D / 4; i += GT) { const f32x4 v = *((const f32x4*)x_in + i); v2u w; w.x = cvtpk(v[0], v[1]); w.y = cvtpk(v[2], v[3]); *((v2u*)XB + i) = w; }
         for (size_t i = gt; i < (size_t)M * 32; i += GT) { const int row = (int)(i >> 5), k = (int)(i & 31); float c, s; sincos_f32angle((float)positions[row] * args.inv[k], c, s);
             ROPE[(size_t)row * 64 + k] = c; ROPE[(size_t)row * 64 + 32 + k] = s; }
-    }
-    grid.sync();
-
+        for (size_t i = gt; i < (size_t)M * 2; i += GT) ST[i] = 0.f;
+        {
+            ALDS float* red = (ALDS float*)(lds + 131072);
+            constexpr int CG0 = 2 * FF / 64, CG1 = NIN / 64, CGL = 2 * CG0 + CG1;
+            for (int cgi = vcu; cgi < CGL * DEPTH; cgi += G) {
+                const int l = cgi / CGL; int r = cgi % CGL; int j = 0;
+                if (r >= CG0) { r -= CG0; j = 1; if (r >= CG1) { r -= CG1; j = 2; } }
+                const int lnidx = (j == 0) ? (l - 1) * 3 + 2 : (j == 1) ? l * 3 : l * 3 + 1;
+                if (lnidx < 0) continue;
+                const int N = (j == 1) ? NIN : 2 * FF, type = (j == 1) ? 2 : 1;
+                const float* W = (j == 0) ? args.in[7] + (size_t)l * D * 2 * FF : (j == 1) ? args.in[2] + (size_t)l * D * NIN : args.in[9] + (size_t)l * D * 2 * FF;
+                const float* gk = args.in[11] + (size_t)lnidx * D; const float* bk = args.in[12] + (size_t)lnidx * D;
+                const int n = r * 64 + lane, sc = src_col(type, n);
+                float c1 = 0.f, b1 = 0.f;
+#pragma unroll 16
+                for (int k = wave * 128; k < wave * 128 + 128; ++k) { const float w = W[(size_t)k * N + sc]; const float gw = gk[k] * w;
+                    c1 += __uint_as_float(cvtpk(gw, 0.f) << 16); b1 += bk[k] * w; }
+                red[(wave * 64 + lane) * 2] = c1; red[(wave * 64 + lane) * 2 + 1] = b1;
+                __syncthreads();
+                if (wave == 0) { float cc = 0.f, bb = 0.f;
+#pragma unroll
+                    for (int w8 = 0; w8 < 8; ++w8) { cc += red[(w8 * 64 + lane) * 2]; bb += red[(w8 * 64 + lane) * 2 + 1]; }
+                    float* dst = CSBW + (size_t)((l * 3 + j) * 2) * CSBW_N; dst[n] = cc; dst[CSBW_N + n] = bb; }
+                __syncthreads();
+            }
+        }
+    }
+    GSYNC();
+
+#define ZERO_ST(buf_) do { int t_ = tid; asm volatile("" : "+v"(t_)); float* z_ = ST + (size_t)(buf_) * M * 2; for (int i_ = vcu * (NWAVES * 64) + t_; i_ < M * 2; i_ += G * NWAVES * 64) z_[i_] = 0.f; } while (0)
     for (int l = 0; l < DEPTH; ++l) {
         unsigned char* wl = ws + WS_W + (size_t)l * WL_STRIDE;
-        const float* lng = args.in[11] + (size_t)l * 3 * D; const float* lnb = args.in[12] + (size_t)l * 3 * D;
-#ifndef NO_G1
-        { pg8::Gemm g{XB, (const bf16*)(wl + W1_OFF), M, 2 * FF, D}; pg8::StaticOrder S; S.init(M, 2 * FF, G, bx); pg8::EpiSwiGLU E{HB, FF};
-          pg8::gemm_phase<pg8::EpiSwiGLU, pg8::StaticOrder, true, true>(lds, g, S, E); }
-#endif
-        grid.sync();
-#ifndef NO_G2
-        { pg8::Gemm g{HB, (const bf16*)(wl + W2_OFF), M, D, FF}; pg8::StaticOrder S; S.init(M, D, G, bx); pg8::EpiRes E{(l == 0) ? x_in : (const float*)out, out, ALPHA, 0.5f};
+        const float* lng = args.in[11]; const float* lnb = args.in[12];
+        { const int k = 3 * l; ZERO_ST(k & 1);
+          const float* cb = CSBW + (size_t)((l * 3 + 0) * 2) * CSBW_N;
+          pg8::Gemm g{XB, (const bf16*)(wl + W1_OFF), M, 2 * FF, D}; pg8::StaticOrder S; S.init(M, 2 * FF, G, bx);
+          pg8::EpiSwiGLU E{HB, FF, pg8::RowLN{(k == 0) ? nullptr : ST + (size_t)((k - 1) & 1) * M * 2, cb, cb + CSBW_N}};
+          for (int rep = 0; rep < REP_G1; ++rep) pg8::gemm_phase<pg8::EpiSwiGLU, pg8::StaticOrder, true, true>(lds, g, S, E); }
+        GSYNC();
+        { const int k = 3 * l;
+          pg8::Gemm g{HB, (const bf16*)(wl + W2_OFF), M, D, FF}; pg8::StaticOrder S; S.init(M, D, G, bx);
+          pg8::EpiRes E{(k == 0) ? x_in : (const float*)out, out, XB, (k == 0) ? nullptr : ST + (size_t)((k - 1) & 1) * M * 2, lng + (size_t)(k > 0 ? k - 1 : 0) * D, lnb + (size_t)(k > 0 ? k - 1 : 0) * D, ST + (size_t)(k & 1) * M * 2, ALPHA, 0.5f};
           pg8::gemm_phase<pg8::EpiRes, pg8::StaticOrder, true, true>(lds, g, S, E); }
-#endif
-        grid.sync();
-        for (int m = gw; m < M; m += NGW) ln_row(out + (size_t)m * D, lng, lnb, out + (size_t)m * D, XB + (size_t)m * D, lane);
-        grid.sync();
-#ifndef NO_G3
-        { pg8::Gemm g{XB, (const bf16*)(wl + WIN_OFF), M, NIN, D}; pg8::StaticOrder S; S.init(M, NIN, G, bx); pg8::EpiQKV E{QKV, ROPE, QSCALE};
+        GSYNC();
+        { const int k = 3 * l + 1; ZERO_ST(k & 1);
+          const float* cb = CSBW + (size_t)((l * 3 + 1) * 2) * CSBW_N;
+          pg8::Gemm g{XB, (const bf16*)(wl + WIN_OFF), M, NIN, D}; pg8::StaticOrder S; S.init(M, NIN, G, bx);
+          pg8::EpiQKV E{QKV, ROPE, QSCALE, pg8::RowLN{ST + (size_t)((k - 1) & 1) * M * 2, cb, cb + CSBW_N}};
           pg8::gemm_phase<pg8::EpiQKV, pg8::StaticOrder, true, true>(lds, g, S, E); }
-#endif
-        grid.sync();
+        GSYNC();
         {
             const float* lv = args.in[4] + (size_t)l * 256;
-            const float a1 = wave_sum(lv[lane] * lv[64 + lane]), a2 = wave_sum(lv[128 + lane] * lv[192 + lane]);
+            int la = lane; asm volatile("" : "+v"(la));
+            const float a1 = wave_sum(lv[la] * lv[64 + la]), a2 = wave_sum(lv[128 + la] * lv[192 + la]);
             const float lam_init = args.lam_init[l], lam = expf(a1) - expf(a2) + lam_init;
             const float* subg = args.in[5] + (size_t)l * 128; const float* sink = args.in[6] + (size_t)l * 8;
-#ifndef NO_DIFF
+            for (int rep = 0; rep < REP_ATT; ++rep) {
             for (int u = vcu; u < 2048; u += G) att::diff_unit(lds, wave, lane, QKV, YM, u, lam, 1.0f - lam_init, subg);
-#endif
-#ifndef NO_SWA
             for (int u = vcu; u < 2048; u += G) att::swa_unit(lds, wave, lane, QKV, YM, u, sink);
-#endif
-        }
-        grid.sync();
-#ifndef NO_G2
-        { pg8::Gemm g{YM, (const bf16*)(wl + WO_OFF), M, D, D}; pg8::StaticOrder S; S.init(M, D, G, bx); pg8::EpiRes E{out, out, ALPHA, 1.0f};
+            }
+        }
+        GSYNC();
+        { const int k = 3 * l + 1;
+          pg8::Gemm g{YM, (const bf16*)(wl + WO_OFF), M, D, D}; pg8::StaticOrder S; S.init(M, D, G, bx);
+          pg8::EpiRes E{out, out, XB, ST + (size_t)((k - 1) & 1) * M * 2, lng + (size_t)(k - 1) * D, lnb + (size_t)(k - 1) * D, ST + (size_t)(k & 1) * M * 2, ALPHA, 1.0f};
           pg8::gemm_phase<pg8::EpiRes, pg8::StaticOrder, true, true>(lds, g, S, E); }
-#endif
-        grid.sync();
-        for (int m = gw; m < M; m += NGW) ln_row(out + (size_t)m * D, lng + D, lnb + D, out + (size_t)m * D, XB + (size_t)m * D, lane);
-        grid.sync();
-#ifndef NO_G1
-        { pg8::Gemm g{XB, (const bf16*)(wl + W3_OFF), M, 2 * FF, D}; pg8::StaticOrder S; S.init(M, 2 * FF, G, bx); pg8::EpiSwiGLU E{HB, FF};
-          pg8::gemm_phase<pg8::EpiSwiGLU, pg8::StaticOrder, true, true>(lds, g, S, E); }
-#endif
-        grid.sync();
-#ifndef NO_G2
-        { pg8::Gemm g{HB, (const bf16*)(wl + W4_OFF), M, D, FF}; pg8::StaticOrder S; S.init(M, D, G, bx); pg8::EpiRes E{out, out, ALPHA, 0.5f};
+        GSYNC();
+        { const int k = 3 * l + 2; ZERO_ST(k & 1);
+          const float* cb = CSBW + (size_t)((l * 3 + 2) * 2) * CSBW_N;
+          pg8::Gemm g{XB, (const bf16*)(wl + W3_OFF), M, 2 * FF, D}; pg8::StaticOrder S; S.init(M, 2 * FF, G, bx);
+          pg8::EpiSwiGLU E{HB, FF, pg8::RowLN{ST + (size_t)((k - 1) & 1) * M * 2, cb, cb + CSBW_N}};
+          for (int rep = 0; rep < REP_G1; ++rep) pg8::gemm_phase<pg8::EpiSwiGLU, pg8::StaticOrder, true, true>(lds, g, S, E); }
+        GSYNC();
+        { const int k = 3 * l + 2;
+          pg8::Gemm g{HB, (const bf16*)(wl + W4_OFF), M, D, FF}; pg8::StaticOrder S; S.init(M, D, G, bx);
+          pg8::EpiRes E{out, out, XB, ST + (size_t)((k - 1) & 1) * M * 2, lng + (size_t)(k - 1) * D, lnb + (size_t)(k - 1) * D, ST + (size_t)(k & 1) * M * 2, ALPHA, 0.5f};
           pg8::gemm_phase<pg8::EpiRes, pg8::StaticOrder, true, true>(lds, g, S, E); }
-#endif
-        grid.sync();
-        for (int m = gw; m < M; m += NGW) ln_row(out + (size_t)m * D, lng + 2 * D, lnb + 2 * D, out + (size_t)m * D, XB + (size_t)m * D, lane);
-        if (l + 1 < DEPTH) grid.sync();
-    }
+        GSYNC();
+    }
+    for (int m = gw; m < M; m += NGW) ln_row(out + (size_t)m * D, args.in[11] + (size_t)11 * D, args.in[12] + (size_t)11 * D, out + (size_t)m * D, XB + (size_t)m * D, lane);
 }
 
 extern "C" void kernel_launch(void* const* d_in, const int* in_sizes, int n_in, void* d_out, int out_size, void* d_ws, size_t ws_size, hipStream_t stream) {
```

Measured after the change: 16.69 ms. -3.9%, faster.
